# Performance work log

Hardware: AMD Instinct MI355X
Metric: run time of the kernel (lower is better)

## Reference

```python
"""Hybrid decoder trunk: 4 post-norm (DeepNorm) layers, each with a parallel-branch
token-mixing sublayer (stick-breaking attention | S5 diagonal SSM + GLU | memory
cross-attention) merged by per-channel sigmoid gates, followed by a SwiGLU FFN sublayer.

Inputs:  x   (BATCH, SEQ, D_MODEL) float32, residual stream
         mem (BATCH, MEM_TOKENS, D_MODEL) float32, fixed memory tokens
         per-layer parameters stacked on a leading DEPTH axis
Output:  (BATCH, SEQ, D_MODEL)
"""
import math
import jax, jax.numpy as jnp
from jax import lax

D_MODEL = 2048
BATCH = 8
SEQ = 4096
DEPTH = 4

SB_HEADS = 8
SB_HEAD_DIM = 128
SB_WIDTH = SB_HEADS * SB_HEAD_DIM
QUERY_BLOCK = 128
SSM_WIDTH = D_MODEL // 4
SSM_GROUP = 16
SSM_GROUPS = SSM_WIDTH // SSM_GROUP
SSM_STATE = 64
SCAN_CHUNK = 128
DT_MIN = 1e-3
DT_MAX = 1e-1
MEM_TOKENS = 256
MEM_HEADS = 4
MEM_HEAD_DIM = 128
MEM_WIDTH = MEM_HEADS * MEM_HEAD_DIM
N_BRANCHES = 3
IN_WIDTH = 3 * SB_WIDTH + SSM_WIDTH + MEM_WIDTH + N_BRANCHES * D_MODEL
D_FF = ((8 * D_MODEL + 3 * 256 - 1) // (3 * 256)) * 256
DN_ALPHA = (2 * DEPTH) ** 0.25
DN_BETA = (8 * DEPTH) ** -0.25
LN_EPS = 1e-5


def _layer_norm(x, g, b):
    xf = x.astype(jnp.float32)
    mu = jnp.mean(xf, axis=-1, keepdims=True)
    var = jnp.mean(jnp.square(xf - mu), axis=-1, keepdims=True)
    return ((xf - mu) * lax.rsqrt(var + LN_EPS) * g + b).astype(x.dtype)


def _stick_breaking_attention(q, k, v):
    """q,k,v: (B, L, H, Dh). Strictly causal stick-breaking weights
    A[t,s] = sigmoid(z_ts) * prod_{s<j<t} (1 - sigmoid(z_tj)), in log space."""
    bsz, seq, heads, dh = q.shape
    scale = dh ** -0.5
    outs = []
    for i in range(seq // QUERY_BLOCK):
        q0 = i * QUERY_BLOCK
        k_end = q0 + QUERY_BLOCK
        z = jnp.einsum('bqhd,bkhd->bhqk', q[:, q0:k_end], k[:, :k_end]).astype(jnp.float32) * scale
        t_idx = q0 + jnp.arange(QUERY_BLOCK)
        s_idx = jnp.arange(k_end)
        causal = s_idx[None, :] < t_idx[:, None]
        log1m = jnp.where(causal, jax.nn.log_sigmoid(-z), 0.0)
        after = lax.cumsum(log1m, axis=3, reverse=True) - log1m
        logw = jnp.where(causal, jax.nn.log_sigmoid(z) + after, -jnp.inf)
        w = jnp.exp(logw).astype(v.dtype)
        outs.append(jnp.einsum('bhqk,bkhd->bqhd', w, v[:, :k_end]))
    return jnp.concatenate(outs, axis=1)


def _ssm_combine(left, right):
    a1, b1 = left
    a2, b2 = right
    return a1 * a2, a2 * b1 + b2


def _s5(u, lam_re, lam_im, log_dt, b_re, b_im, c_re, c_im, d_skip):
    """u: (B, L, SSM_WIDTH). Grouped MIMO complex-diagonal SSM, ZOH discretised.
    Returns Re(C h_t) + D * u_t, (B, L, SSM_WIDTH) float32."""
    f32 = jnp.float32
    bsz, seq, _ = u.shape
    uf = u.astype(f32)
    lam = lax.complex(lam_re.astype(f32), lam_im.astype(f32))
    dt = jnp.exp(log_dt.astype(f32))[:, None]
    lam_bar = jnp.exp(lam * dt)
    b_bar = ((lam_bar - 1.0) / lam)[..., None] * lax.complex(b_re.astype(f32), b_im.astype(f32))
    c = lax.complex(c_re.astype(f32), c_im.astype(f32))
    n_chunks = seq // SCAN_CHUNK
    u_chunks = uf.reshape(bsz, n_chunks, SCAN_CHUNK, SSM_GROUPS, SSM_GROUP).transpose(1, 0, 2, 3, 4)

    def chunk_step(h_prev, uc):
        bu = jnp.einsum('gpc,btgc->btgp', b_bar, uc.astype(jnp.complex64))
        a = jnp.broadcast_to(lam_bar, bu.shape)
        a_cum, h_loc = lax.associative_scan(_ssm_combine, (a, bu), axis=1)
        h_all = h_loc + a_cum * h_prev[:, None]
        y = jnp.real(jnp.einsum('gcp,btgp->btgc', c, h_all))
        return h_all[:, -1], y

    h0 = jnp.zeros((bsz, SSM_GROUPS, SSM_STATE), jnp.complex64)
    _, ys = lax.scan(chunk_step, h0, u_chunks)
    y = ys.transpose(1, 0, 2, 3, 4).reshape(bsz, seq, SSM_WIDTH)
    return y + d_skip.astype(f32) * uf


def _memory_attention(q, mem, w_kv):
    """q: (B, L, MEM_WIDTH); mem: (B, M, D). Softmax cross-attention over all memory tokens."""
    bsz, seq, _ = q.shape
    kv = jnp.einsum('bmd,de->bme', mem, w_kv)
    k, v = jnp.split(kv, 2, axis=-1)
    qh = q.reshape(bsz, seq, MEM_HEADS, MEM_HEAD_DIM)
    kh = k.reshape(bsz, MEM_TOKENS, MEM_HEADS, MEM_HEAD_DIM)
    vh = v.reshape(bsz, MEM_TOKENS, MEM_HEADS, MEM_HEAD_DIM)
    s = jnp.einsum('blhd,bmhd->bhlm', qh, kh).astype(jnp.float32) * (MEM_HEAD_DIM ** -0.5)
    p = jax.nn.softmax(s, axis=-1).astype(v.dtype)
    return jnp.einsum('bhlm,bmhd->blhd', p, vh).reshape(bsz, seq, MEM_WIDTH)


def setup_inputs(seed: int = 0) -> dict:
    key = jax.random.key(seed)
    ks = jax.random.split(key, 24)
    f32 = jnp.float32

    def nrm(k, shape, scale):
        return jax.random.normal(k, shape, f32) * scale

    n_idx = jnp.arange(SSM_STATE, dtype=f32)
    lam_im_base = jnp.broadcast_to(math.pi * n_idx, (DEPTH, SSM_GROUPS, SSM_STATE))
    return {
        "x": nrm(ks[0], (BATCH, SEQ, D_MODEL), 1.0),
        "mem": nrm(ks[1], (BATCH, MEM_TOKENS, D_MODEL), 1.0),
        "w_in": nrm(ks[2], (DEPTH, D_MODEL, IN_WIDTH), D_MODEL ** -0.5),
        "b_in": nrm(ks[3], (DEPTH, IN_WIDTH), 0.02),
        "sb_w_out": nrm(ks[4], (DEPTH, SB_WIDTH, D_MODEL), SB_WIDTH ** -0.5),
        "ssm_lambda_re": -0.5 + nrm(ks[5], (DEPTH, SSM_GROUPS, SSM_STATE), 0.01),
        "ssm_lambda_im": lam_im_base + nrm(ks[6], (DEPTH, SSM_GROUPS, SSM_STATE), 0.01),
        "ssm_log_dt": jax.random.uniform(ks[7], (DEPTH, SSM_GROUPS), f32, math.log(DT_MIN), math.log(DT_MAX)),
        "ssm_b_re": nrm(ks[8], (DEPTH, SSM_GROUPS, SSM_STATE, SSM_GROUP), (2 * SSM_GROUP) ** -0.5),
        "ssm_b_im": nrm(ks[9], (DEPTH, SSM_GROUPS, SSM_STATE, SSM_GROUP), (2 * SSM_GROUP) ** -0.5),
        "ssm_c_re": nrm(ks[10], (DEPTH, SSM_GROUPS, SSM_GROUP, SSM_STATE), (2 * SSM_STATE) ** -0.5),
        "ssm_c_im": nrm(ks[11], (DEPTH, SSM_GROUPS, SSM_GROUP, SSM_STATE), (2 * SSM_STATE) ** -0.5),
        "ssm_d": nrm(ks[12], (DEPTH, SSM_WIDTH), 1.0),
        "ssm_w_glu": nrm(ks[13], (DEPTH, SSM_WIDTH, 2 * SSM_WIDTH), SSM_WIDTH ** -0.5),
        "ssm_w_out": nrm(ks[14], (DEPTH, SSM_WIDTH, D_MODEL), SSM_WIDTH ** -0.5),
        "mem_w_kv": nrm(ks[15], (DEPTH, D_MODEL, 2 * MEM_WIDTH), D_MODEL ** -0.5),
        "mem_w_out": nrm(ks[16], (DEPTH, MEM_WIDTH, D_MODEL), MEM_WIDTH ** -0.5),
        "w_o": nrm(ks[17], (DEPTH, D_MODEL, D_MODEL), DN_BETA * D_MODEL ** -0.5),
        "ln1_g": 1.0 + nrm(ks[18], (DEPTH, D_MODEL), 0.02),
        "ln1_b": nrm(ks[19], (DEPTH, D_MODEL), 0.02),
        "ffn_w_gate_up": nrm(ks[20], (DEPTH, D_MODEL, 2 * D_FF), D_MODEL ** -0.5),
        "ffn_w_down": nrm(ks[21], (DEPTH, D_FF, D_MODEL), DN_BETA * D_FF ** -0.5),
        "ln2_g": 1.0 + nrm(ks[22], (DEPTH, D_MODEL), 0.02),
        "ln2_b": nrm(ks[23], (DEPTH, D_MODEL), 0.02),
    }


def reference(x, mem, w_in, b_in, sb_w_out, ssm_lambda_re, ssm_lambda_im, ssm_log_dt,
              ssm_b_re, ssm_b_im, ssm_c_re, ssm_c_im, ssm_d, ssm_w_glu, ssm_w_out,
              mem_w_kv, mem_w_out, w_o, ln1_g, ln1_b, ffn_w_gate_up, ffn_w_down,
              ln2_g, ln2_b):
    bsz, seq, _ = x.shape
    splits = [SB_WIDTH, 2 * SB_WIDTH, 3 * SB_WIDTH,
              3 * SB_WIDTH + SSM_WIDTH, 3 * SB_WIDTH + SSM_WIDTH + MEM_WIDTH]
    for l in range(DEPTH):
        proj = jnp.einsum('bld,de->ble', x, w_in[l]) + b_in[l]
        q_sb, k_sb, v_sb, u_ssm, q_mem, gate_logits = jnp.split(proj, splits, axis=-1)

        hs = (bsz, seq, SB_HEADS, SB_HEAD_DIM)
        sb = _stick_breaking_attention(q_sb.reshape(hs), k_sb.reshape(hs), v_sb.reshape(hs))
        p_sb = jnp.einsum('ble,ed->bld', sb.reshape(bsz, seq, SB_WIDTH), sb_w_out[l])

        y = _s5(u_ssm, ssm_lambda_re[l], ssm_lambda_im[l], ssm_log_dt[l], ssm_b_re[l], ssm_b_im[l],
                ssm_c_re[l], ssm_c_im[l], ssm_d[l])
        g = jax.nn.gelu(y).astype(x.dtype)
        glu_a, glu_b = jnp.split(jnp.einsum('ble,ef->blf', g, ssm_w_glu[l]), 2, axis=-1)
        p_ssm = jnp.einsum('ble,ed->bld', glu_a * jax.nn.sigmoid(glu_b), ssm_w_out[l])

        mm = _memory_attention(q_mem, mem, mem_w_kv[l])
        p_mem = jnp.einsum('ble,ed->bld', mm, mem_w_out[l])

        gates = jax.nn.sigmoid(gate_logits.astype(jnp.float32)).astype(x.dtype)
        gates = gates.reshape(bsz, seq, N_BRANCHES, D_MODEL)
        merged = gates[:, :, 0] * p_sb + gates[:, :, 1] * p_ssm + gates[:, :, 2] * p_mem
        mix_out = jnp.einsum('bld,de->ble', merged, w_o[l])
        x = _layer_norm(DN_ALPHA * x + mix_out, ln1_g[l], ln1_b[l])

        gate_up = jnp.einsum('bld,df->blf', x, ffn_w_gate_up[l])
        f_gate, f_up = jnp.split(gate_up, 2, axis=-1)
        ffn_out = jnp.einsum('blf,fd->bld', jax.nn.silu(f_gate) * f_up, ffn_w_down[l])
        x = _layer_norm(DN_ALPHA * x + ffn_out, ln2_g[l], ln2_b[l])
    return x
```

## Files before the change

### kernel.hip

```cpp
#include <hip/hip_runtime.h>
#include <cstdio>
#include <cstdint>

#define LAS __attribute__((address_space(3)))
#define GAS __attribute__((address_space(1)))
typedef unsigned short bf16;
typedef short bf16x8 __attribute__((ext_vector_type(8)));
typedef short s16x4 __attribute__((ext_vector_type(4)));
typedef float f32x2 __attribute__((ext_vector_type(2)));
typedef float f32x4 __attribute__((ext_vector_type(4)));
typedef float f32x16 __attribute__((ext_vector_type(16)));
typedef unsigned u32x2 __attribute__((ext_vector_type(2)));
typedef unsigned u32x4 __attribute__((ext_vector_type(4)));
typedef _Float16 h16x8 __attribute__((ext_vector_type(8)));
typedef float f32x8 __attribute__((ext_vector_type(8)));

constexpr int BATCH = 8, SEQ = 4096, DM = 2048, DEPTH = 4, M = BATCH * SEQ;
constexpr int SBW = 1024, SSMW = 512, MEMW = 512, INW = 10240, DFF = 5632, MEMT = 256;
constexpr int NG = 32, NP = 64, TCH = 32, NCH = SEQ / TCH, ROWS_G = BATCH * NCH  , K2 = TCH * 16 + 128  ;
constexpr float DN_ALPHA = 1.681792830507429f;
constexpr float LN_EPS = 1e-5f;
constexpr float LOG2E = 1.4426950408889634f;
constexpr float ATT_C = 0.08838834764831845f * 1.4426950408889634f;

constexpr size_t MiB = 1u << 20;
constexpr size_t WS_CTL = 0, CTL_ZERO_BYTES = 1 * MiB;
constexpr size_t WS_BT_IN = 1 * MiB;
constexpr size_t WS_BT_CAT = WS_BT_IN + 40 * MiB;
constexpr size_t WS_BT_GLU = WS_BT_CAT + 8 * MiB;
constexpr size_t WS_BT_KV = WS_BT_GLU + 1 * MiB;
constexpr size_t WS_BT_O = WS_BT_KV + 4 * MiB;
constexpr size_t WS_BT_GU = WS_BT_O + 8 * MiB;
constexpr size_t WS_BT_DN = WS_BT_GU + 44 * MiB;
constexpr size_t WS_BT_S1 = WS_BT_DN + 22 * MiB;
constexpr size_t WS_BT_S2 = WS_BT_S1 + 8 * MiB;
constexpr size_t WS_KC = WS_BT_S2 + 20 * MiB;
constexpr size_t WS_LP = WS_KC + 4 * MiB;
constexpr size_t WS_CF = WS_LP + 2304 * 1024;
constexpr size_t WS_STAT = WS_CF + 128 * 1024;
constexpr size_t WS_XB = WS_LP + 3 * MiB;
constexpr size_t WS_QKV = WS_XB + 128 * MiB;
constexpr size_t WS_GATES = WS_QKV + 192 * MiB;
constexpr size_t WS_HID = WS_QKV;
constexpr size_t WS_QM = WS_GATES + 384 * MiB;
constexpr size_t WS_A2 = WS_QM + 32 * MiB;
constexpr size_t WS_S = WS_A2 + 40 * MiB;
constexpr size_t WS_KVM = WS_S + 16 * MiB;
constexpr size_t WS_MEMB = WS_KVM + 4 * MiB;
constexpr size_t WS_ACAT = WS_MEMB + 8 * MiB;
constexpr size_t WS_GBUF = WS_ACAT + 128 * MiB;
constexpr size_t WS_MERGED = WS_XB;
constexpr size_t WS_BT_KV4 = WS_GBUF + 32 * MiB;
constexpr size_t WS_KVM4 = WS_BT_KV4 + 16 * MiB;
constexpr size_t WS_PRE = WS_KVM4 + 16 * MiB;
constexpr size_t WS_END = WS_PRE + 128 * MiB;
static_assert(WS_HID + (size_t)M * DFF * 2 <= WS_QM, "hid overlay");
constexpr size_t WS_ALT_DELTA = (WS_GATES + 192 * MiB) - WS_BT_IN;
static_assert(WS_GATES + 192 * MiB >= WS_HID + (size_t)M * DFF * 2 && WS_GATES + 192 * MiB + (WS_KC - WS_BT_IN) <= WS_QM, "second weight copy");
static_assert((size_t)4 * 32 * 33 * 64 * 8 <= 2304 * 1024 && (size_t)4 * 32 * 64 * 8 <= 128 * 1024 && WS_STAT + (size_t)M * 8 <= WS_XB, "LP/CF/STAT");

constexpr int CW_BAR = 4096;
constexpr int CW_GBAR = 8192;

constexpr int RING_BYTES = 131072;
constexpr int MISC_OFF = RING_BYTES;
constexpr int ATTWS_OFF = RING_BYTES + 512;
constexpr int ATTFLG_OFF = ATTWS_OFF + 2048;
constexpr int LDS_BYTES = 147456;

typedef __bf16 bf16x2_t __attribute__((ext_vector_type(2)));
__device__ __forceinline__ unsigned cvt_pk_bf16(float lo, float hi) { f32x2 v = {lo, hi}; bf16x2_t b = __builtin_convertvector(v, bf16x2_t); return __builtin_bit_cast(unsigned, b); }
__device__ __forceinline__ unsigned rne_w7(float v) { const unsigned u = __float_as_uint(v); return (u + 0xFFFFu + ((u >> 17) & 1u)) & 0xFFFE0000u; }
__device__ __forceinline__ unsigned cvt_pk_w7(float lo, float hi) { return (rne_w7(lo) >> 16) | rne_w7(hi); }
__device__ __forceinline__ float bf_lo(unsigned w) { return __uint_as_float(w << 16); }
__device__ __forceinline__ float bf_hi(unsigned w) { return __uint_as_float(w & 0xffff0000u); }
__device__ __forceinline__ float fast_sigmoid(float v) { return __builtin_amdgcn_rcpf(1.0f + __builtin_amdgcn_exp2f(-v * LOG2E)); }
__device__ __forceinline__ unsigned pack_gate4(f32x4 g) { unsigned w = 0u; w = __builtin_amdgcn_cvt_pk_u8_f32(g[0] * 256.0f - 0.5f, 0, w); w = __builtin_amdgcn_cvt_pk_u8_f32(g[1] * 256.0f - 0.5f, 1, w);
    w = __builtin_amdgcn_cvt_pk_u8_f32(g[2] * 256.0f - 0.5f, 2, w); w = __builtin_amdgcn_cvt_pk_u8_f32(g[3] * 256.0f - 0.5f, 3, w); return w; }
__device__ __forceinline__ f32x4 unpack_gate4(unsigned w) { const f32x4 q = {(float)(w & 0xffu), (float)((w >> 8) & 0xffu), (float)((w >> 16) & 0xffu), (float)(w >> 24)};
    return q * (1.0f / 256.0f) + (0.5f / 256.0f); }
__device__ __forceinline__ u32x4 pack8(f32x4 a, f32x4 b) { u32x4 w; w.x = cvt_pk_bf16(a[0], a[1]); w.y = cvt_pk_bf16(a[2], a[3]); w.z = cvt_pk_bf16(b[0], b[1]); w.w = cvt_pk_bf16(b[2], b[3]); return w; }
__device__ __forceinline__ u32x4 pack8_w7(f32x4 a, f32x4 b) { u32x4 w; w.x = cvt_pk_w7(a[0], a[1]); w.y = cvt_pk_w7(a[2], a[3]); w.z = cvt_pk_w7(b[0], b[1]); w.w = cvt_pk_w7(b[2], b[3]); return w; }
__device__ __forceinline__ void unpack8(u32x4 w, f32x4& a, f32x4& b) { a = (f32x4){bf_lo(w.x), bf_hi(w.x), bf_lo(w.y), bf_hi(w.y)}; b = (f32x4){bf_lo(w.z), bf_hi(w.z), bf_lo(w.w), bf_hi(w.w)}; }

namespace pg8 {
constexpr int BM = 256, BK = 64, HALF = 128, HTB = HALF * BK * 2, STAGE_BYTES = 8 * HTB, NXCD = 8, WGM = 4;
__host__ __device__ __forceinline__ int lds_byte(int r, int c) { const int st = (r >> 4) * 2 + (c >> 5), rr = r & 15, cc = c & 31, ob = rr * 64 + cc * 2; return st * 1024 + (ob ^ (((ob >> 9) & 1) << 5)); }
__host__ __device__ __forceinline__ void stage_rc(int b, int& R, int& C) { const int st = b / 1024, sb = b % 1024, swz = sb ^ (((sb >> 9) & 1) << 5); R = (st >> 1) * 16 + swz / 64; C = (st & 1) * 32 + (swz % 64) / 2; }
__host__ __device__ __forceinline__ int perm32(int rho) { const int n = rho >> 4, i = rho & 15; return 8 * (i >> 2) + 4 * n + (i & 3); }

constexpr int BJ = 32;
struct Unit { int pm, pn, k0, nt, tag; };
struct Gemm { const bf16* A; const bf16* Bt; int lda, ldb; };

__device__ __forceinline__ void tile_of(int wgid, int nM, int nN, int& pm, int& pn) {
    const int nwg = nM * nN;
    { const int q = nwg / NXCD, r = nwg % NXCD, xcd = wgid % NXCD, off = wgid / NXCD; wgid = (xcd < r ? xcd * (q + 1) : r * (q + 1) + (xcd - r) * q) + off; }
    const int nig = WGM * nN, gid = wgid / nig, fm = gid * WGM, gsz = (nM - fm) < WGM ? (nM - fm) : WGM;
    pm = fm + ((wgid % nig) % gsz); pn = (wgid % nig) / gsz;
}
struct StaticOrder {
    int nM, nN, nwg, G, c, nt;
    __device__ __forceinline__ void init(int Mr, int Nc, int K, int G_, int c_) { nM = Mr / BM; nN = Nc / BM; nwg = nM * nN; G = G_; c = c_; nt = K / BK; }
    __device__ __forceinline__ bool next(int i, Unit& u) const {
        const long L = (long)i * G + c; if (L >= nwg) return false;
        tile_of((int)L, nM, nN, u.pm, u.pn); u.k0 = 0; u.nt = nt; u.tag = 0; return true; }
};
struct MergeOrder {
    int nM, nN, nwg, G, c;
    __device__ __forceinline__ void init(int Mr, int Nc, int G_, int c_) { nM = Mr / BM; nN = Nc / BM; nwg = nM * nN; G = G_; c = c_; }
    __device__ __forceinline__ bool next(int i, Unit& u) const {
        const int ti = i / 3, j = i - 3 * ti; const long L = (long)ti * G + c; if (L >= nwg) return false;
        tile_of((int)L, nM, nN, u.pm, u.pn); u.tag = j; u.k0 = (j == 0) ? 0 : (j == 1 ? 1024 : 1536); u.nt = (j == 0) ? 16 : 8; return true; }
};
struct S5Order1 {
    int G, c;
    __device__ __forceinline__ bool next(int i, Unit& u) const {
        const int L = i * G + c; if (L >= 128) return false;
        u.pm = L; u.pn = L >> 2; u.k0 = 0; u.nt = 8; u.tag = 0; return true; }
};
struct S5Order2L {
    int G, c;
    __device__ __forceinline__ bool next(int i, Unit& u) const {
        const int L = (i >> 1) * G + c; if (L >= 128) return false;
        u.pm = L; u.pn = (L >> 2) * 2 + (i & 1); u.k0 = 0; u.nt = 10; u.tag = 0; return true; }
};
struct S5Order2 {
    int G, c;
    __device__ __forceinline__ bool next(int i, Unit& u) const {
        const int L = i * G + c; if (L >= 256) return false;
        const int g = L >> 3, r = L & 7; u.pm = g * 4 + (r >> 1); u.pn = g * 2 + (r & 1); u.k0 = 0; u.nt = 10; u.tag = 0; return true; }
};

template <class Epi, class Sched>
__device__ __forceinline__ void gemm_phase(LAS unsigned char* lds, const Gemm g, const Sched& S, const Epi& E) {
    int tid = threadIdx.x; asm volatile("" : "+v"(tid));
    const int wid = __builtin_amdgcn_readfirstlane(tid >> 6), lane = tid & 63, wr = wid >> 2, wc = wid & 3, fr = lane & 15, fq = lane >> 4;
    unsigned voffA[2], voffB[2];
#pragma unroll
    for (int i = 0; i < 2; ++i) { int R, C; stage_rc(tid * 16 + i * 8192, R, C); const int Rb = Epi::PERM ? (64 * (R >> 5) + perm32(R & 31)) : R;
        voffA[i] = (unsigned)(R * g.lda + C) * 2u; voffB[i] = (unsigned)(Rb * g.ldb + C) * 2u; }
    const size_t kstep = (size_t)(BK * 2);
    const size_t hA = (size_t)HALF * g.lda * 2, hB = (size_t)(Epi::PERM ? BJ : HALF) * g.ldb * 2;
    const size_t tA = 2 * hA, tB = (size_t)BM * g.ldb * 2;
    const unsigned ldsw = (unsigned)wid * 1024u;
    const int aoff = lds_byte(wr * 64 + fr, fq * 8), boff = lds_byte(wc * 32 + fr, fq * 8);
#define PG8_SA(b, h) (((b) * 2 + (h)) * HTB)
#define PG8_SB(b, h) ((4 + (b) * 2 + (h)) * HTB)
#define PG8_STAGE(bufoff, gbase, voff) do { _Pragma("unroll") for (int _i = 0; _i < 2; ++_i) \
        __builtin_amdgcn_global_load_lds((const unsigned*)((const char*)(gbase) + (voff)[_i]), (LAS unsigned*)(lds + (bufoff) + ldsw + _i * 8192), 16, 0, 0); } while (0)
#define PG8_LDA(dst, b, h) do { _Pragma("unroll") for (int m = 0; m < 4; ++m) _Pragma("unroll") for (int k = 0; k < 2; ++k) dst[m][k] = *(const LAS bf16x8*)(lds + PG8_SA(b, h) + aoff + m * 2048 + k * 1024); } while (0)
#define PG8_LDB(dst, b, h) do { _Pragma("unroll") for (int n = 0; n < 2; ++n) _Pragma("unroll") for (int k = 0; k < 2; ++k) dst[n][k] = *(const LAS bf16x8*)(lds + PG8_SB(b, h) + boff + n * 2048 + k * 1024); } while (0)
#define PG8_MMA(ai, bj, At, Bt) do { __builtin_amdgcn_s_setprio(1); _Pragma("unroll") for (int m = 0; m < 4; ++m) _Pragma("unroll") for (int n = 0; n < 2; ++n) _Pragma("unroll") for (int k = 0; k < 2; ++k) \
        acc[ai][bj][m][n] = __builtin_amdgcn_mfma_f32_16x16x32_bf16(Bt[n][k], At[m][k], acc[ai][bj][m][n], 0, 0, 0); __builtin_amdgcn_s_setprio(0); } while (0)
#define PG8_WAIT_V(n) asm volatile("s_waitcnt vmcnt(" #n ")" ::: "memory")
#define PG8_WAIT_L(n) asm volatile("s_waitcnt lgkmcnt(" #n ")" ::: "memory")
#define PG8_BAR __builtin_amdgcn_s_barrier()
#define PG8_SCHED __builtin_amdgcn_sched_barrier(0)
    Unit cur, nxt; int ui = 0;
    if (!S.next(0, cur)) return;
    f32x4 acc[2][2][4][2];
#pragma unroll
    for (int a = 0; a < 2; ++a)
#pragma unroll
        for (int b = 0; b < 2; ++b)
#pragma unroll
            for (int m = 0; m < 4; ++m)
#pragma unroll
                for (int n = 0; n < 2; ++n) acc[a][b][m][n] = (f32x4){0.f, 0.f, 0.f, 0.f};
    bf16x8 At[4][2], B0[2][2], B1[2][2];
    const char* cA = (const char*)g.A + (size_t)cur.pm * tA + (size_t)cur.k0 * 2; const char* cB = (const char*)g.Bt + (size_t)cur.pn * tB + (size_t)cur.k0 * 2;
    PG8_STAGE(PG8_SB(0, 0), cB, voffB); PG8_STAGE(PG8_SB(0, 1), cB + hB, voffB); PG8_STAGE(PG8_SA(0, 0), cA, voffA); PG8_STAGE(PG8_SA(0, 1), cA + hA, voffA);
    if (wr == 1) PG8_BAR;
    PG8_WAIT_V(2); PG8_BAR;
    PG8_STAGE(PG8_SB(1, 0), cB + kstep, voffB); PG8_STAGE(PG8_SA(1, 0), cA + kstep, voffA); PG8_STAGE(PG8_SB(1, 1), cB + hB + kstep, voffB);
    PG8_WAIT_V(6); PG8_BAR;
    for (;;) {
        const bool has_next = S.next(ui + 1, nxt);
        const char* nA = has_next ? (const char*)g.A + (size_t)nxt.pm * tA + (size_t)nxt.k0 * 2 : cA; const char* nB = has_next ? (const char*)g.Bt + (size_t)nxt.pn * tB + (size_t)nxt.k0 * 2 : cB;
        const int nt = cur.nt;
        for (int t = 0; t < nt; t += 2) {
            const bool last = (t == nt - 2);
            const char* a1 = cA + (size_t)(t + 1) * kstep;
            const char* a2 = last ? nA : cA + (size_t)(t + 2) * kstep; const char* b2 = last ? nB : cB + (size_t)(t + 2) * kstep;
            const char* a3 = a2 + kstep; const char* b3 = b2 + kstep;
            PG8_LDB(B0, 0, 0); PG8_LDB(B1, 0, 1); PG8_SCHED; PG8_LDA(At, 0, 0); PG8_STAGE(PG8_SA(1, 1), a1 + hA, voffA);
            PG8_WAIT_V(8); PG8_WAIT_L(0); PG8_BAR; PG8_MMA(0, 0, At, B0); PG8_MMA(0, 1, At, B1); PG8_BAR; PG8_SCHED;
            PG8_LDA(At, 0, 1); PG8_STAGE(PG8_SB(0, 0), b2, voffB); PG8_STAGE(PG8_SB(0, 1), b2 + hB, voffB); PG8_STAGE(PG8_SA(0, 0), a2, voffA);
            PG8_WAIT_V(8); PG8_WAIT_L(0); PG8_BAR; PG8_MMA(1, 0, At, B0); PG8_MMA(1, 1, At, B1); PG8_BAR; PG8_SCHED;
            PG8_LDB(B0, 1, 0); PG8_LDB(B1, 1, 1); PG8_SCHED; PG8_LDA(At, 1, 0); PG8_STAGE(PG8_SA(0, 1), a2 + hA, voffA);
            PG8_WAIT_V(8); PG8_WAIT_L(0); PG8_BAR; PG8_MMA(0, 0, At, B0); PG8_MMA(0, 1, At, B1); PG8_BAR; PG8_SCHED;
            PG8_LDA(At, 1, 1); PG8_STAGE(PG8_SB(1, 0), b3, voffB); PG8_STAGE(PG8_SB(1, 1), b3 + hB, voffB); PG8_STAGE(PG8_SA(1, 0), a3, voffA);
            PG8_WAIT_V(8); PG8_WAIT_L(0); PG8_BAR; PG8_MMA(1, 0, At, B0); PG8_MMA(1, 1, At, B1); PG8_BAR; PG8_SCHED;
        }
        if (wr == 0) PG8_BAR;
        E(acc, cur, wr, wc, fr, fq);
        if (!has_next) break;
        if (!E.keep(cur)) {
            bf16x8 zf = {0, 0, 0, 0, 0, 0, 0, 0}; asm volatile("" : "+v"(zf));
#pragma unroll
            for (int a = 0; a < 2; ++a)
#pragma unroll
                for (int b = 0; b < 2; ++b)
#pragma unroll
                    for (int m = 0; m < 4; ++m)
#pragma unroll
                        for (int n = 0; n < 2; ++n) acc[a][b][m][n] = __builtin_amdgcn_mfma_f32_16x16x32_bf16(zf, zf, (f32x4){0.f, 0.f, 0.f, 0.f}, 0, 0, 0);
        }
        cur = nxt; cA = nA; cB = nB; ++ui;
        if (wr == 1) PG8_BAR;
    }
    PG8_WAIT_V(0);
    PG8_BAR;
#undef PG8_SA
#undef PG8_SB
#undef PG8_STAGE
#undef PG8_LDA
#undef PG8_LDB
#undef PG8_MMA
#undef PG8_WAIT_V
#undef PG8_WAIT_L
#undef PG8_BAR
#undef PG8_SCHED
}

typedef f32x4 Acc[2][2][4][2];
__device__ __forceinline__ void store_pair128(void* pv, size_t row8_bytes, u32x4 d0, u32x4 d1, bool lo) { char* p = (char*)pv;
    u32x4 s0, s1;
#pragma unroll
    for (int i = 0; i < 4; ++i) { const unsigned snd = lo ? d1[i] : d0[i]; const unsigned rcv = (unsigned)__builtin_amdgcn_mov_dpp((int)snd, 0x128, 0xf, 0xf, true); s0[i] = lo ? d0[i] : rcv; s1[i] = lo ? rcv : d1[i]; }
    *(u32x4*)p = s0; *(u32x4*)(p + row8_bytes) = s1;
}
struct EpiInProj {
    static constexpr bool PERM = true;
    const float* bias; bf16* qkv; bf16* a2; bf16* qm; unsigned char* gates;
    __device__ __forceinline__ bool keep(const Unit&) const { return false; }
    __device__ __forceinline__ void operator()(Acc& acc, const Unit& u, int wr, int wc, int fr, int fq) const {
        const int rowb = u.pm * BM + wr * 64 + fr, colb = u.pn * BM + wc * 64 + 8 * fq;
        bf16* base; int sA, sM2, sM1, r8 = 0; bool sig = false; const bool lo = fr < 8; const int rowx = rowb - fr + (fr & 7), cx = lo ? 0 : BJ;
        if (u.pn < 12) { base = qkv + (size_t)rowx * 3072 + colb + cx; sA = 128 * 3072; sM2 = 32 * 3072; sM1 = 16 * 3072; r8 = 8 * 3072 * 2; }
        else if (u.pn < 14) { const int ch = colb - 3072, gg = ch >> 4, c = ch & 15;
            base = a2 + ((size_t)(gg * ROWS_G + u.pm * 8 + wr * 2) * K2 + fr * 16 + c); sA = 4 * K2; sM2 = K2; sM1 = 256; }
        else if (u.pn < 16) { base = qm + (size_t)rowx * 512 + (colb - 3584) + cx; sA = 128 * 512; sM2 = 32 * 512; sM1 = 16 * 512; r8 = 8 * 512 * 2; }
        else { base = (bf16*)(gates + (size_t)rowb * 6144 + (colb - 4096)); sA = 64 * 6144; sM2 = 16 * 6144; sM1 = 8 * 6144; sig = true; }
        const int sB = (u.pn >= 12 && u.pn < 14) ? 2 * ROWS_G * K2 : (u.pn >= 16 ? BJ / 2 : BJ);
        f32x4 bv[2][2];
#pragma unroll
        for (int bj = 0; bj < 2; ++bj)
#pragma unroll
            for (int n = 0; n < 2; ++n) bv[bj][n] = *(const f32x4*)(bias + colb + bj * BJ + 4 * n);
#pragma unroll
        for (int ai = 0; ai < 2; ++ai)
#pragma unroll
            for (int m = 0; m < 4; ++m) { bf16* rowp = base + (size_t)ai * sA + (size_t)(m >> 1) * sM2 + (size_t)(m & 1) * sM1; u32x4 pk[2];
#pragma unroll
                for (int bj = 0; bj < 2; ++bj) { f32x4 v0 = acc[ai][bj][m][0] + bv[bj][0], v1 = acc[ai][bj][m][1] + bv[bj][1];
                    if (sig) {
#pragma unroll
                        for (int e = 0; e < 4; ++e) { v0[e] = fast_sigmoid(v0[e]); v1[e] = fast_sigmoid(v1[e]); }
                        *(u32x2*)(rowp + (size_t)bj * sB) = (u32x2){pack_gate4(v0), pack_gate4(v1)}; }
                    else pk[bj] = pack8(v0, v1); }
                if (!sig) { if (r8) store_pair128(rowp, (size_t)r8, pk[0], pk[1], lo); else { *(u32x4*)rowp = pk[0]; *(u32x4*)(rowp + (size_t)sB) = pk[1]; } } }
    }
};
struct EpiStoreBf16 {
    static constexpr bool PERM = true;
    bf16* O; int ldc;
    __device__ __forceinline__ bool keep(const Unit&) const { return false; }
    __device__ __forceinline__ void operator()(Acc& acc, const Unit& u, int wr, int wc, int fr, int fq) const {
        const int row0 = u.pm * BM + wr * 64 + fr, colb = u.pn * BM + wc * 64 + 8 * fq;
#pragma unroll
        for (int ai = 0; ai < 2; ++ai)
#pragma unroll
            for (int m = 0; m < 4; ++m)
#pragma unroll
                for (int bj = 0; bj < 2; ++bj) *(u32x4*)(O + (size_t)(row0 + ai * HALF + m * 16) * ldc + colb + bj * BJ) = pack8(acc[ai][bj][m][0], acc[ai][bj][m][1]);
    }
};
template <int MODE> struct EpiGated {
    static constexpr bool PERM = true;
    bf16* O; int ldc;
    __device__ __forceinline__ bool keep(const Unit&) const { return false; }
    __device__ __forceinline__ void operator()(Acc& acc, const Unit& u, int wr, int wc, int fr, int fq) const {
        const int row0 = u.pm * BM + wr * 64 + fr, col = u.pn * HALF + wc * 32 + 8 * fq;
#pragma unroll
        for (int ai = 0; ai < 2; ++ai)
#pragma unroll
            for (int m = 0; m < 4; ++m) { f32x4 o[2];
#pragma unroll
                for (int n = 0; n < 2; ++n)
#pragma unroll
                    for (int e = 0; e < 4; ++e) { const float a = acc[ai][0][m][n][e], b = acc[ai][1][m][n][e]; o[n][e] = (MODE == 0) ? a * fast_sigmoid(a) * b : a * fast_sigmoid(b); }
                *(u32x4*)(O + (size_t)(row0 + ai * HALF + m * 16) * ldc + col) = pack8(o[0], o[1]); }
    }
};
struct EpiMerge {
    static constexpr bool PERM = true;
    const unsigned char* gates; bf16* O;
    __device__ __forceinline__ bool keep(const Unit& u) const { return u.tag < 2; }
    __device__ __forceinline__ void operator()(Acc& acc, const Unit& u, int wr, int wc, int fr, int fq) const {
        const int row0 = u.pm * BM + wr * 64 + fr, colb = u.pn * BM + wc * 64 + 8 * fq, j = u.tag;
#pragma unroll
        for (int ai = 0; ai < 2; ++ai)
#pragma unroll
            for (int m = 0; m < 4; ++m) { const int row = row0 + ai * HALF + m * 16;
#pragma unroll
                for (int bj = 0; bj < 2; ++bj) { const int col = colb + bj * BJ; const unsigned char* gp = gates + (size_t)row * 6144 + j * 2048 + col;
                    const u32x2 gw = *(const u32x2*)gp; const f32x4 g0 = unpack_gate4(gw.x), g1 = unpack_gate4(gw.y);
                    if (j < 2) { const u32x2 hw = *(const u32x2*)(gp + 2048); const f32x4 h0 = unpack_gate4(hw.x), h1 = unpack_gate4(hw.y);
#pragma unroll
                        for (int e = 0; e < 4; ++e) { acc[ai][bj][m][0][e] *= g0[e] * __builtin_amdgcn_rcpf(fmaxf(h0[e], 1e-30f)); acc[ai][bj][m][1][e] *= g1[e] * __builtin_amdgcn_rcpf(fmaxf(h1[e], 1e-30f)); } }
                    else *(u32x4*)(O + (size_t)row * 2048 + col) = pack8(acc[ai][bj][m][0] * g0, acc[ai][bj][m][1] * g1); } }
    }
};
struct EpiRes {
    static constexpr bool PERM = true;
    const float* x; _Float16* pre; const f32x2* st; const float* gam; const float* bet;
    __device__ __forceinline__ bool keep(const Unit&) const { return false; }
    __device__ __forceinline__ void operator()(Acc& acc, const Unit& u, int wr, int wc, int fr, int fq) const {
        const int row0 = u.pm * BM + wr * 64 + fr, colb = u.pn * BM + wc * 64 + 8 * fq;
        const bool lo = fr < 8; const size_t sbase = (size_t)(row0 - fr + (fr & 7)) * DM + colb + (lo ? 0 : BJ);
        f32x4 gv[2][2], bv[2][2];
        if (!x) {
#pragma unroll
            for (int bj = 0; bj < 2; ++bj)
#pragma unroll
                for (int n = 0; n < 2; ++n) { gv[bj][n] = *(const f32x4*)(gam + colb + bj * BJ + 4 * n) * DN_ALPHA; bv[bj][n] = *(const f32x4*)(bet + colb + bj * BJ + 4 * n) * DN_ALPHA; }
        }
        if (x) {
#pragma unroll
            for (int ai = 0; ai < 2; ++ai)
#pragma unroll
                for (int m = 0; m < 4; ++m) { const size_t ro = (size_t)(row0 + ai * HALF + m * 16) * DM + colb; u32x4 dd[2];
#pragma unroll
                    for (int bj = 0; bj < 2; ++bj) { const f32x4 r0 = *(const f32x4*)(x + ro + bj * BJ), r1 = *(const f32x4*)(x + ro + bj * BJ + 4);
                        const f32x4 o0 = r0 * DN_ALPHA + acc[ai][bj][m][0], o1 = r1 * DN_ALPHA + acc[ai][bj][m][1];
                        const f32x8 o = {o0[0], o0[1], o0[2], o0[3], o1[0], o1[1], o1[2], o1[3]};
                        dd[bj] = __builtin_bit_cast(u32x4, __builtin_convertvector(o, h16x8)); }
                    store_pair128(pre + sbase + (size_t)(ai * HALF + m * 16) * DM, (size_t)8 * DM * 2, dd[0], dd[1], lo);
                    if (m & 1) asm volatile("" ::: "memory"); }
        } else {
#pragma unroll
            for (int ai = 0; ai < 2; ++ai)
#pragma unroll
              for (int mp = 0; mp < 4; mp += 2) {
                f32x2 ms[2]; h16x8 rr[2][2];
#pragma unroll
                for (int m = 0; m < 2; ++m) { const int row = row0 + ai * HALF + (mp + m) * 16; ms[m] = st[row];
#pragma unroll
                    for (int bj = 0; bj < 2; ++bj) rr[m][bj] = *(const h16x8*)(pre + (size_t)row * DM + colb + bj * BJ); }
                asm volatile("" ::: "memory");
#pragma unroll
                for (int m = 0; m < 2; ++m) { u32x4 dd[2];
#pragma unroll
                    for (int bj = 0; bj < 2; ++bj) { const f32x8 r = __builtin_convertvector(rr[m][bj], f32x8);
                        const f32x4 r0 = {r[0], r[1], r[2], r[3]}, r1 = {r[4], r[5], r[6], r[7]};
                        const f32x4 o0 = ((r0 - ms[m].x) * ms[m].y) * gv[bj][0] + bv[bj][0] + acc[ai][bj][mp + m][0], o1 = ((r1 - ms[m].x) * ms[m].y) * gv[bj][1] + bv[bj][1] + acc[ai][bj][mp + m][1];
                        const f32x8 o = {o0[0], o0[1], o0[2], o0[3], o1[0], o1[1], o1[2], o1[3]};
                        dd[bj] = __builtin_bit_cast(u32x4, __builtin_convertvector(o, h16x8)); }
                    store_pair128(pre + sbase + (size_t)(ai * HALF + (mp + m) * 16) * DM, (size_t)8 * DM * 2, dd[0], dd[1], lo); }
                asm volatile("" ::: "memory"); }
        }
    }
};
struct EpiS1 {
    static constexpr bool PERM = false;
    float* S;
    __device__ __forceinline__ bool keep(const Unit&) const { return false; }
    __device__ __forceinline__ void operator()(Acc& acc, const Unit& u, int wr, int wc, int fr, int fq) const {
        const int row0 = u.pm * BM + wr * 64 + fr, colb = wc * 32 + 4 * fq;
#pragma unroll
        for (int ai = 0; ai < 2; ++ai)
#pragma unroll
            for (int m = 0; m < 4; ++m)
#pragma unroll
                for (int n = 0; n < 2; ++n) *(f32x4*)(S + (size_t)(row0 + ai * HALF + m * 16) * 128 + colb + n * 16) = acc[ai][0][m][n];
    }
};
struct EpiS2 {
    static constexpr bool PERM = true;
    const bf16* a2; const float* dskip; bf16* gbuf;
    __device__ __forceinline__ bool keep(const Unit&) const { return false; }
    __device__ __forceinline__ void operator()(Acc& acc, const Unit& u, int wr, int wc, int fr, int fq) const {
        const int R0 = u.pm * BM + wr * 64 + fr, gg = u.pm >> 2, nb = (u.pn & 1) * BM + wc * 64 + 8 * fq;
#pragma unroll
        for (int bj = 0; bj < 2; ++bj) { const int np = nb + bj * BJ, i = np >> 4, c0 = np & 15;
            const f32x4 d0 = *(const f32x4*)(dskip + gg * 16 + c0), d1 = *(const f32x4*)(dskip + gg * 16 + c0 + 4);
#pragma unroll
            for (int ai = 0; ai < 2; ++ai)
#pragma unroll
                for (int m = 0; m < 4; ++m) { const int R = R0 + ai * HALF + m * 16; const int token = (R & (ROWS_G - 1)) * TCH + i;
                    f32x4 u0, u1; unpack8(*(const u32x4*)(a2 + (size_t)R * K2 + i * 16 + c0), u0, u1);
                    f32x4 y0 = acc[ai][bj][m][0] + d0 * u0, y1 = acc[ai][bj][m][1] + d1 * u1;
#pragma unroll
                    for (int e = 0; e < 4; ++e) { { const float y = y0[e]; const float t = 1.5957691216057308f * y * (1.0f + 0.044715f * y * y); y0[e] = y * fast_sigmoid(t); }
                                                  { const float y = y1[e]; const float t = 1.5957691216057308f * y * (1.0f + 0.044715f * y * y); y1[e] = y * fast_sigmoid(t); } }
                    *(u32x4*)(gbuf + (size_t)token * 512 + gg * 16 + c0) = pack8(y0, y1); } }
    }
};
}

namespace att {
constexpr int QBLK = 32, KVBLK = 64;
constexpr int SHM_T = 16384;
#define KSWZ(row, colB) ((row) * 256 + ((colB) ^ (((row) & 7) << 4)))
#define SBAR() __builtin_amdgcn_sched_barrier(0)
__device__ __forceinline__ int crow(int r, int hi) { return (r & 3) + 8 * (r >> 2) + 4 * hi; }
__device__ __forceinline__ void qkt(f32x16& p0, f32x16& p1, const LAS char* Ks, const bf16x8* qr, int r32, int hi) {
    p0 = f32x16{}; p1 = f32x16{};
    bf16x8 kf[16];
#pragma unroll
    for (int d0 = 0; d0 < 8; ++d0) { const int cb = (d0 * 16 + hi * 8) * 2;
        kf[2 * d0] = *(const LAS bf16x8*)(Ks + KSWZ(r32, cb)); kf[2 * d0 + 1] = *(const LAS bf16x8*)(Ks + KSWZ(32 + r32, cb)); }
    SBAR();
#pragma unroll
    for (int d0 = 0; d0 < 8; ++d0) {
        p0 = __builtin_amdgcn_mfma_f32_32x32x16_bf16(kf[2 * d0], qr[d0], p0, 0, 0, 0);
        p1 = __builtin_amdgcn_mfma_f32_32x32x16_bf16(kf[2 * d0 + 1], qr[d0], p1, 0, 0, 0); }
}
__device__ __forceinline__ int v_st(int k, int c) { const int kk = (k & ~0xC) | ((k & 4) << 1) | ((k & 8) >> 1); return ((kk >> 3) * 4 + (c >> 5)) * 512 + ((kk & 7) * 32 + (c & 31)) * 2; }
__device__ __forceinline__ int v_rd_base(int lane) { return ((lane & 3) << 3) | (((lane >> 2) & 3) << 6) | (((lane >> 4) & 1) << 5) | (((lane >> 5) & 1) << 8); }
constexpr int v_rd_off(int d0, int ks, int half) { return d0 * 512 + ks * 4096 + half * 2048; }
template <int OFF> __device__ __forceinline__ s16x4 tr_read(int vb) { s16x4 r; asm volatile("ds_read_b64_tr_b16 %0, %1 offset:%2" : "=&v"(r) : "v"(vb), "i"(OFF) : "memory"); return r; }
template <int D0> __device__ __forceinline__ void pv_one(f32x16& od, int vb, bf16x8 pa0, bf16x8 pa1, bf16x8 pa2, bf16x8 pa3) {
    const s16x4 l0 = tr_read<v_rd_off(D0, 0, 0)>(vb), h0 = tr_read<v_rd_off(D0, 0, 1)>(vb), l1 = tr_read<v_rd_off(D0, 1, 0)>(vb), h1 = tr_read<v_rd_off(D0, 1, 1)>(vb);
    const s16x4 l2 = tr_read<v_rd_off(D0, 2, 0)>(vb), h2 = tr_read<v_rd_off(D0, 2, 1)>(vb), l3 = tr_read<v_rd_off(D0, 3, 0)>(vb), h3 = tr_read<v_rd_off(D0, 3, 1)>(vb);
    asm volatile("s_waitcnt lgkmcnt(0)" ::: "memory"); SBAR();
#define PK(L, H) (bf16x8){L[0], L[1], L[2], L[3], H[0], H[1], H[2], H[3]}
    od = __builtin_amdgcn_mfma_f32_32x32x16_bf16(pa0, PK(l0, h0), od, 0, 0, 0);
    od = __builtin_amdgcn_mfma_f32_32x32x16_bf16(pa1, PK(l1, h1), od, 0, 0, 0);
    od = __builtin_amdgcn_mfma_f32_32x32x16_bf16(pa2, PK(l2, h2), od, 0, 0, 0);
    od = __builtin_amdgcn_mfma_f32_32x32x16_bf16(pa3, PK(l3, h3), od, 0, 0, 0);
#undef PK
}
__device__ __forceinline__ void pv_d0(f32x16* o, int vb, bf16x8 pa0, bf16x8 pa1, bf16x8 pa2, bf16x8 pa3) {
    pv_one<0>(o[0], vb, pa0, pa1, pa2, pa3); pv_one<1>(o[1], vb, pa0, pa1, pa2, pa3); pv_one<2>(o[2], vb, pa0, pa1, pa2, pa3); pv_one<3>(o[3], vb, pa0, pa1, pa2, pa3);
}
#define PK4(P, BASE, OUT) do { unsigned a0 = cvt_pk_bf16(P[BASE + 0], P[BASE + 1]), a1 = cvt_pk_bf16(P[BASE + 2], P[BASE + 3]);   \
    unsigned b0 = cvt_pk_bf16(P[BASE + 4], P[BASE + 5]), b1 = cvt_pk_bf16(P[BASE + 6], P[BASE + 7]);                              \
    auto r0 = __builtin_amdgcn_permlane32_swap(a0, b0, false, false); auto r1 = __builtin_amdgcn_permlane32_swap(a1, b1, false, false); \
    u32x4 w = {r0[0], r1[0], r0[1], r1[1]}; OUT = __builtin_bit_cast(bf16x8, w); } while (0)

__device__ __forceinline__ void sb_weights(f32x16& p0, f32x16& p1, float& carry, int jb, int qrel, int hi) {
// ... 385 lines not shown
                const float* x = args.in[0];
                size_t ch = gt;
                for (; ch + (size_t)3 * NGT < (size_t)M * DM / 8; ch += (size_t)4 * NGT) {
                    f32x4 a[4], b[4];
#pragma unroll
                    for (int q = 0; q < 4; ++q) { a[q] = *(const f32x4*)(x + (ch + (size_t)q * NGT) * 8); b[q] = *(const f32x4*)(x + (ch + (size_t)q * NGT) * 8 + 4); }
#pragma unroll
                    for (int q = 0; q < 4; ++q) *(u32x4*)(XB + (ch + (size_t)q * NGT) * 8) = pack8(a[q], b[q]); }
                for (; ch < (size_t)M * DM / 8; ch += NGT) { const f32x4 a = *(const f32x4*)(x + ch * 8), b = *(const f32x4*)(x + ch * 8 + 4); *(u32x4*)(XB + ch * 8) = pack8(a, b); }
            }
            __syncthreads(); } }
            else if (mix_on) {
            if (vcu < 128) {
                { pg8::Gemm g{A2, CUR(BT_S1), K2, 512}; pg8::S5Order1 S{G, vcu}; pg8::EpiS1 E{SS};
                  pg8::gemm_phase(lds, g, S, E); }
                asm volatile("s_waitcnt vmcnt(0)" ::: "memory"); __syncthreads();
                { FRESH_IDS();
                  if (wave < 2) for (int L = vcu; L < 128; L += G) {
                    const int g = L >> 2, b = (L & 3) * 2 + wave, lg = l * NG + g, p = lane;
                    const f32x2 a = LP[(size_t)(lg * 33 + TCH) * 64 + p];
                    float hr = 0.f, hi_ = 0.f;
                    const size_t R0 = (size_t)g * ROWS_G + b * NCH;
                    const float* sp = SS + R0 * 128 + p; bf16* dp = A2 + R0 * K2 + 512 + p;
#pragma unroll 1
                    for (int k0 = 0; k0 < NCH; k0 += 32) {
                        float sr_[32], si_[32];
#pragma unroll
                        for (int i = 0; i < 32; ++i) { sr_[i] = sp[(size_t)(k0 + i) * 128]; si_[i] = sp[(size_t)(k0 + i) * 128 + 64]; }
                        asm volatile("" ::: "memory");
#pragma unroll
                        for (int i = 0; i < 32; ++i) {
                            bf16* dst = dp + (size_t)(k0 + i) * K2;
                            dst[0] = (bf16)(cvt_pk_bf16(hr, 0.f) & 0xffffu); dst[64] = (bf16)(cvt_pk_bf16(hi_, 0.f) & 0xffffu);
                            const float nr = a.x * hr - a.y * hi_ + sr_[i], ni = a.x * hi_ + a.y * hr + si_[i];
                            hr = nr; hi_ = ni;
                        }
                    }
                  } }
                asm volatile("s_waitcnt vmcnt(0)" ::: "memory"); __syncthreads();
                { pg8::Gemm g{A2, CUR(BT_S2), K2, K2}; pg8::S5Order2L S{G, vcu}; pg8::EpiS2 E{A2, args.in[12] + (size_t)l * SSMW, GBUF};
                  pg8::gemm_phase(lds, g, S, E); }
            }
            for (int o = vcu; o < 256; o += G) {
                const int s0 = (o < 128) ? 2 * o : 256 + 6 * (o - 128), ns = (o < 128) ? 2 : 6;
                for (int j = 0; j < ns; ++j) {
                    const int su = s0 + j, bh = su >> 4, qb = su & 15, b = bh >> 3, h = bh & 7;
                    const size_t row0 = (size_t)b * SEQ;
                    att::sb_unit<3072, 3072, 2048>(QKV + (row0 + qb * 256) * 3072 + h * 128, QKV + row0 * 3072 + 1024 + h * 128, QKV + row0 * 3072 + 2048 + h * 128,
                                                    ACAT + (row0 + qb * 256) * 2048 + h * 128, qb, (LAS char*)lds, (LAS unsigned*)(lds + ATTFLG_OFF));
                }
            }
            for (int u = vcu; u < 256; u += G) {
                const int b = u >> 5, h = (u >> 3) & 3, qb = (u & 7) * 2;
                const size_t row0 = (size_t)b * SEQ + qb * 256;
                att::mem_unit<512, DEPTH * 1024, 2048>(QM + row0 * 512 + h * 128, KVM4 + (size_t)b * MEMT * DEPTH * 1024 + l * 1024 + h * 128, KVM4 + (size_t)b * MEMT * DEPTH * 1024 + l * 1024 + 512 + h * 128,
                                                ACAT + row0 * 2048 + 1536 + h * 128, 2, (LAS char*)lds, (LAS float*)(lds + ATTWS_OFF) + wave * 64);
            }
            __syncthreads(); }
          } }
        SEAM(P + 4);
        if (INL(5)) {
            pg8::Gemm g{GBUF, CUR(BT_GLU), SSMW, SSMW}; pg8::StaticOrder S; S.init(M, 1024, SSMW, G, bx); pg8::EpiGated<1> E{ACAT + 1024, 2048};
            pg8::gemm_phase(lds, g, S, E);
        }
        GSEAM(P + 5);
        if (INL(6)) {
            pg8::Gemm g{ACAT, CUR(BT_CAT), DM, DM}; pg8::MergeOrder S; S.init(M, DM, G, bx); pg8::EpiMerge E{GATES, MERGED};
            pg8::gemm_phase(lds, g, S, E);
        }
        GSEAM(P + 6);
        if (INL(7)) {
            pg8::Gemm g{MERGED, CUR(BT_O), DM, DM}; pg8::StaticOrder S; S.init(M, DM, DM, G, bx); pg8::EpiRes E{l == 0 ? args.in[0] : nullptr, PRE, STAT, args.in[22] + (size_t)(l > 0 ? l - 1 : 0) * DM, args.in[23] + (size_t)(l > 0 ? l - 1 : 0) * DM};
            pg8::gemm_phase(lds, g, S, E);
        }
        GSEAM(P + 7);
        if (INL(8)) { FRESH_IDS(); LN_PHASE(args.in[18] + (size_t)l * DM, args.in[19] + (size_t)l * DM, false); }
        SEAM(P + 8);
        if (INL(9)) {
            pg8::Gemm g{XB, CUR(BT_GU), DM, DM}; pg8::StaticOrder S; S.init(M, 2 * DFF, DM, G, bx); pg8::EpiGated<0> E{HID, DFF};
            pg8::gemm_phase(lds, g, S, E);
        }
        GSEAM(P + 9);
        if (INL(10)) {
            pg8::Gemm g{HID, CUR(BT_DN), DFF, DFF}; pg8::StaticOrder S; S.init(M, DM, DFF, G, bx); pg8::EpiRes E{nullptr, PRE, STAT, args.in[18] + (size_t)l * DM, args.in[19] + (size_t)l * DM};
            pg8::gemm_phase(lds, g, S, E);
        }
        if (l == DEPTH - 1) { GSEAM(P + 10); if (INL(11)) { FRESH_IDS(); LN_PHASE(args.in[22] + (size_t)l * DM, args.in[23] + (size_t)l * DM, true); } }
        else if (IN(P + 10) && IN(P + 12)) xcd_barrier(gbar);
    }
#undef IN
#undef SEAM
}

#ifndef MK_SPLIT
#define MK_SPLIT 0
#endif
extern "C" void kernel_launch(void* const* d_in, const int* in_sizes, int n_in, void* d_out, int out_size, void* d_ws, size_t ws_size, hipStream_t stream) {
    static int grid = 0;
    if (grid == 0) {
        if (n_in != 24 || in_sizes[0] != M * DM || out_size != M * DM || ws_size < WS_END) { fprintf(stderr, "kernel_launch: shape mismatch (n_in %d, in0 %d, out %d, ws %zu, need %zu)\n", n_in, n_in > 0 ? in_sizes[0] : -1, out_size, ws_size, (size_t)WS_END); grid = -1; return; }
        int dev = 0, cus = 0, per_cu = 0;
        if (hipGetDevice(&dev) != hipSuccess || hipDeviceGetAttribute(&cus, hipDeviceAttributeMultiprocessorCount, dev) != hipSuccess) { grid = -1; return; }
        if (hipFuncSetAttribute((const void*)hybrid_fwd, hipFuncAttributeMaxDynamicSharedMemorySize, LDS_BYTES) != hipSuccess) { fprintf(stderr, "kernel_launch: hipFuncSetAttribute failed\n"); grid = -1; return; }
        if (hipOccupancyMaxActiveBlocksPerMultiprocessor(&per_cu, (const void*)hybrid_fwd, NWAVES * 64, LDS_BYTES) != hipSuccess || per_cu < 1) { fprintf(stderr, "kernel_launch: occupancy query reports %d\n", per_cu); }
        (void)hipGetLastError();
        grid = cus;
    }
    if (grid < 0) return;
    if (hipMemsetAsync((char*)d_ws + WS_CTL, 0, CTL_ZERO_BYTES, stream) != hipSuccess) return;
    Args a{};
    for (int i = 0; i < 24; ++i) a.in[i] = (const float*)d_in[i];
    a.out = (float*)d_out; a.ws = (unsigned char*)d_ws;
#if MK_SPLIT
    for (int p = 0; p < N_PHASES; ++p) { a.ph_lo = p; a.ph_hi = p + 1; hipLaunchKernelGGL(hybrid_fwd, dim3(grid), dim3(NWAVES * 64), LDS_BYTES, stream, a); }
#else
    a.ph_lo = 0; a.ph_hi = N_PHASES;
    hipLaunchKernelGGL(hybrid_fwd, dim3(grid), dim3(NWAVES * 64), LDS_BYTES, stream, a);
#endif
    const hipError_t le = hipPeekAtLastError();
    if (le != hipSuccess) fprintf(stderr, "kernel_launch: launch failed: %s\n", hipGetErrorName(le));
}
```

Before: 15.40 ms.

## Store FFN hidden in row-pair interleaved layout and revert in-proj paired stores

The SwiGLU epilogue now writes the hidden activation in a layout that interleaves 32-column chunks of two adjacent rows. The down-projection GEMM reads A through a new 'apair' addressing mode that matches this layout, doubling the K-step stride. The aim is more contiguous global reads and writes for the hidden tensor. The in-projection epilogue also drops its DPP row-pair exchange stores in favour of plain 16-byte stores, and store_pair128 is moved and retyped for the residual epilogue only.

Measured after the change: 15.32 ms (median of 2 runs). About the same (-0.5%).

```diff
diff --git a/kernel.hip b/kernel.hip
--- a/kernel.hip
+++ b/kernel.hip
@@ -91,7 +91,7 @@
 
 constexpr int BJ = 32;
 struct Unit { int pm, pn, k0, nt, tag; };
-struct Gemm { const bf16* A; const bf16* Bt; int lda, ldb; };
+struct Gemm { const bf16* A; const bf16* Bt; int lda, ldb; int apair; };
 
 __device__ __forceinline__ void tile_of(int wgid, int nM, int nN, int& pm, int& pn) {
     const int nwg = nM * nN;
@@ -139,8 +139,8 @@
     unsigned voffA[2], voffB[2];
 #pragma unroll
     for (int i = 0; i < 2; ++i) { int R, C; stage_rc(tid * 16 + i * 8192, R, C); const int Rb = Epi::PERM ? (64 * (R >> 5) + perm32(R & 31)) : R;
-        voffA[i] = (unsigned)(R * g.lda + C) * 2u; voffB[i] = (unsigned)(Rb * g.ldb + C) * 2u; }
-    const size_t kstep = (size_t)(BK * 2);
+        voffA[i] = g.apair ? (unsigned)((R >> 1) * 2 * g.lda + (C >> 5) * 64 + (R & 1) * 32 + (C & 31)) * 2u : (unsigned)(R * g.lda + C) * 2u; voffB[i] = (unsigned)(Rb * g.ldb + C) * 2u; }
+    const size_t kstep = (size_t)(BK * 2), kstepA = g.apair ? 2 * kstep : kstep;
     const size_t hA = (size_t)HALF * g.lda * 2, hB = (size_t)(Epi::PERM ? BJ : HALF) * g.ldb * 2;
     const size_t tA = 2 * hA, tB = (size_t)BM * g.ldb * 2;
     const unsigned ldsw = (unsigned)wid * 1024u;
@@ -173,7 +173,7 @@
     PG8_STAGE(PG8_SB(0, 0), cB, voffB); PG8_STAGE(PG8_SB(0, 1), cB + hB, voffB); PG8_STAGE(PG8_SA(0, 0), cA, voffA); PG8_STAGE(PG8_SA(0, 1), cA + hA, voffA);
     if (wr == 1) PG8_BAR;
     PG8_WAIT_V(2); PG8_BAR;
-    PG8_STAGE(PG8_SB(1, 0), cB + kstep, voffB); PG8_STAGE(PG8_SA(1, 0), cA + kstep, voffA); PG8_STAGE(PG8_SB(1, 1), cB + hB + kstep, voffB);
+    PG8_STAGE(PG8_SB(1, 0), cB + kstep, voffB); PG8_STAGE(PG8_SA(1, 0), cA + kstepA, voffA); PG8_STAGE(PG8_SB(1, 1), cB + hB + kstep, voffB);
     PG8_WAIT_V(6); PG8_BAR;
     for (;;) {
         const bool has_next = S.next(ui + 1, nxt);
@@ -181,9 +181,9 @@
         const int nt = cur.nt;
         for (int t = 0; t < nt; t += 2) {
             const bool last = (t == nt - 2);
-            const char* a1 = cA + (size_t)(t + 1) * kstep;
-            const char* a2 = last ? nA : cA + (size_t)(t + 2) * kstep; const char* b2 = last ? nB : cB + (size_t)(t + 2) * kstep;
-            const char* a3 = a2 + kstep; const char* b3 = b2 + kstep;
+            const char* a1 = cA + (size_t)(t + 1) * kstepA;
+            const char* a2 = last ? nA : cA + (size_t)(t + 2) * kstepA; const char* b2 = last ? nB : cB + (size_t)(t + 2) * kstep;
+            const char* a3 = a2 + kstepA; const char* b3 = b2 + kstep;
             PG8_LDB(B0, 0, 0); PG8_LDB(B1, 0, 1); PG8_SCHED; PG8_LDA(At, 0, 0); PG8_STAGE(PG8_SA(1, 1), a1 + hA, voffA);
             PG8_WAIT_V(8); PG8_WAIT_L(0); PG8_BAR; PG8_MMA(0, 0, At, B0); PG8_MMA(0, 1, At, B1); PG8_BAR; PG8_SCHED;
             PG8_LDA(At, 0, 1); PG8_STAGE(PG8_SB(0, 0), b2, voffB); PG8_STAGE(PG8_SB(0, 1), b2 + hB, voffB); PG8_STAGE(PG8_SA(0, 0), a2, voffA);
@@ -225,23 +225,17 @@
 }
 
 typedef f32x4 Acc[2][2][4][2];
-__device__ __forceinline__ void store_pair128(void* pv, size_t row8_bytes, u32x4 d0, u32x4 d1, bool lo) { char* p = (char*)pv;
-    u32x4 s0, s1;
-#pragma unroll
-    for (int i = 0; i < 4; ++i) { const unsigned snd = lo ? d1[i] : d0[i]; const unsigned rcv = (unsigned)__builtin_amdgcn_mov_dpp((int)snd, 0x128, 0xf, 0xf, true); s0[i] = lo ? d0[i] : rcv; s1[i] = lo ? rcv : d1[i]; }
-    *(u32x4*)p = s0; *(u32x4*)(p + row8_bytes) = s1;
-}
 struct EpiInProj {
     static constexpr bool PERM = true;
     const float* bias; bf16* qkv; bf16* a2; bf16* qm; unsigned char* gates;
     __device__ __forceinline__ bool keep(const Unit&) const { return false; }
     __device__ __forceinline__ void operator()(Acc& acc, const Unit& u, int wr, int wc, int fr, int fq) const {
         const int rowb = u.pm * BM + wr * 64 + fr, colb = u.pn * BM + wc * 64 + 8 * fq;
-        bf16* base; int sA, sM2, sM1, r8 = 0; bool sig = false; const bool lo = fr < 8; const int rowx = rowb - fr + (fr & 7), cx = lo ? 0 : BJ;
-        if (u.pn < 12) { base = qkv + (size_t)rowx * 3072 + colb + cx; sA = 128 * 3072; sM2 = 32 * 3072; sM1 = 16 * 3072; r8 = 8 * 3072 * 2; }
+        bf16* base; int sA, sM2, sM1; bool sig = false;
+        if (u.pn < 12) { base = qkv + (size_t)rowb * 3072 + colb; sA = 128 * 3072; sM2 = 32 * 3072; sM1 = 16 * 3072; }
         else if (u.pn < 14) { const int ch = colb - 3072, gg = ch >> 4, c = ch & 15;
             base = a2 + ((size_t)(gg * ROWS_G + u.pm * 8 + wr * 2) * K2 + fr * 16 + c); sA = 4 * K2; sM2 = K2; sM1 = 256; }
-        else if (u.pn < 16) { base = qm + (size_t)rowx * 512 + (colb - 3584) + cx; sA = 128 * 512; sM2 = 32 * 512; sM1 = 16 * 512; r8 = 8 * 512 * 2; }
+        else if (u.pn < 16) { base = qm + (size_t)rowb * 512 + (colb - 3584); sA = 128 * 512; sM2 = 32 * 512; sM1 = 16 * 512; }
         else { base = (bf16*)(gates + (size_t)rowb * 6144 + (colb - 4096)); sA = 64 * 6144; sM2 = 16 * 6144; sM1 = 8 * 6144; sig = true; }
         const int sB = (u.pn >= 12 && u.pn < 14) ? 2 * ROWS_G * K2 : (u.pn >= 16 ? BJ / 2 : BJ);
         f32x4 bv[2][2];
@@ -252,15 +246,14 @@
 #pragma unroll
         for (int ai = 0; ai < 2; ++ai)
 #pragma unroll
-            for (int m = 0; m < 4; ++m) { bf16* rowp = base + (size_t)ai * sA + (size_t)(m >> 1) * sM2 + (size_t)(m & 1) * sM1; u32x4 pk[2];
+            for (int m = 0; m < 4; ++m) { bf16* rowp = base + (size_t)ai * sA + (size_t)(m >> 1) * sM2 + (size_t)(m & 1) * sM1;
 #pragma unroll
                 for (int bj = 0; bj < 2; ++bj) { f32x4 v0 = acc[ai][bj][m][0] + bv[bj][0], v1 = acc[ai][bj][m][1] + bv[bj][1];
                     if (sig) {
 #pragma unroll
                         for (int e = 0; e < 4; ++e) { v0[e] = fast_sigmoid(v0[e]); v1[e] = fast_sigmoid(v1[e]); }
                         *(u32x2*)(rowp + (size_t)bj * sB) = (u32x2){pack_gate4(v0), pack_gate4(v1)}; }
-                    else pk[bj] = pack8(v0, v1); }
-                if (!sig) { if (r8) store_pair128(rowp, (size_t)r8, pk[0], pk[1], lo); else { *(u32x4*)rowp = pk[0]; *(u32x4*)(rowp + (size_t)sB) = pk[1]; } } }
+                    else *(u32x4*)(rowp + (size_t)bj * sB) = pack8(v0, v1); } }
     }
 };
 struct EpiStoreBf16 {
@@ -291,7 +284,9 @@
                 for (int n = 0; n < 2; ++n)
 #pragma unroll
                     for (int e = 0; e < 4; ++e) { const float a = acc[ai][0][m][n][e], b = acc[ai][1][m][n][e]; o[n][e] = (MODE == 0) ? a * fast_sigmoid(a) * b : a * fast_sigmoid(b); }
-                *(u32x4*)(O + (size_t)(row0 + ai * HALF + m * 16) * ldc + col) = pack8(o[0], o[1]); }
+                const int r = row0 + ai * HALF + m * 16;
+                bf16* dst = (MODE == 0) ? O + (size_t)(r >> 1) * 2 * ldc + (size_t)(col >> 5) * 64 + (r & 1) * 32 + (col & 31) : O + (size_t)r * ldc + col;
+                *(u32x4*)dst = pack8(o[0], o[1]); }
     }
 };
 struct EpiMerge {
@@ -313,6 +308,12 @@
                     else *(u32x4*)(O + (size_t)row * 2048 + col) = pack8(acc[ai][bj][m][0] * g0, acc[ai][bj][m][1] * g1); } }
     }
 };
+__device__ __forceinline__ void store_pair128(_Float16* p, size_t row8, u32x4 d0, u32x4 d1, bool lo) {
+    u32x4 s0, s1;
+#pragma unroll
+    for (int i = 0; i < 4; ++i) { const unsigned snd = lo ? d1[i] : d0[i]; const unsigned rcv = (unsigned)__builtin_amdgcn_mov_dpp((int)snd, 0x128, 0xf, 0xf, true); s0[i] = lo ? d0[i] : rcv; s1[i] = lo ? rcv : d1[i]; }
+    *(u32x4*)p = s0; *(u32x4*)(p + row8) = s1;
+}
 struct EpiRes {
     static constexpr bool PERM = true;
     const float* x; _Float16* pre; const f32x2* st; const float* gam; const float* bet;
@@ -337,7 +338,7 @@
                         const f32x4 o0 = r0 * DN_ALPHA + acc[ai][bj][m][0], o1 = r1 * DN_ALPHA + acc[ai][bj][m][1];
                         const f32x8 o = {o0[0], o0[1], o0[2], o0[3], o1[0], o1[1], o1[2], o1[3]};
                         dd[bj] = __builtin_bit_cast(u32x4, __builtin_convertvector(o, h16x8)); }
-                    store_pair128(pre + sbase + (size_t)(ai * HALF + m * 16) * DM, (size_t)8 * DM * 2, dd[0], dd[1], lo);
+                    store_pair128(pre + sbase + (size_t)(ai * HALF + m * 16) * DM, (size_t)8 * DM, dd[0], dd[1], lo);
                     if (m & 1) asm volatile("" ::: "memory"); }
         } else {
 #pragma unroll
@@ -358,7 +359,7 @@
                         const f32x4 o0 = ((r0 - ms[m].x) * ms[m].y) * gv[bj][0] + bv[bj][0] + acc[ai][bj][mp + m][0], o1 = ((r1 - ms[m].x) * ms[m].y) * gv[bj][1] + bv[bj][1] + acc[ai][bj][mp + m][1];
                         const f32x8 o = {o0[0], o0[1], o0[2], o0[3], o1[0], o1[1], o1[2], o1[3]};
                         dd[bj] = __builtin_bit_cast(u32x4, __builtin_convertvector(o, h16x8)); }
-                    store_pair128(pre + sbase + (size_t)(ai * HALF + (mp + m) * 16) * DM, (size_t)8 * DM * 2, dd[0], dd[1], lo); }
+                    store_pair128(pre + sbase + (size_t)(ai * HALF + (mp + m) * 16) * DM, (size_t)8 * DM, dd[0], dd[1], lo); }
                 asm volatile("" ::: "memory"); }
         }
     }
@@ -910,7 +911,7 @@
         }
         GSEAM(P + 9);
         if (INL(10)) {
-            pg8::Gemm g{HID, CUR(BT_DN), DFF, DFF}; pg8::StaticOrder S; S.init(M, DM, DFF, G, bx); pg8::EpiRes E{nullptr, PRE, STAT, args.in[18] + (size_t)l * DM, args.in[19] + (size_t)l * DM};
+            pg8::Gemm g{HID, CUR(BT_DN), DFF, DFF, 1}; pg8::StaticOrder S; S.init(M, DM, DFF, G, bx); pg8::EpiRes E{nullptr, PRE, STAT, args.in[18] + (size_t)l * DM, args.in[19] + (size_t)l * DM};
             pg8::gemm_phase(lds, g, S, E);
         }
         if (l == DEPTH - 1) { GSEAM(P + 10); if (INL(11)) { FRESH_IDS(); LN_PHASE(args.in[22] + (size_t)l * DM, args.in[23] + (size_t)l * DM, true); } }
```
